# Kernel optimization log

Measured on AMD Instinct MI355X. Metric: run time of the kernel, lower is better.

The kernel has to match this reference:

```python
import math
import jax, jax.numpy as jnp
from jax import lax

D_MODEL = 4096
BATCH = 2
SEQ = 8192
DEPTH = 2

D_MIX = D_MODEL
HEAD_DIM = 128
ATTN_GROUPS = ((128, 1), (512, 4), (2048, 16))
ATTN_HEADS_PER_GROUP = 4
ATTN_HEADS = ATTN_HEADS_PER_GROUP * len(ATTN_GROUPS)
D_ATTN = ATTN_HEADS * HEAD_DIM
ATTN_BLOCK = 128
ROPE_THETA = 500000.0
ROPE_DIM = HEAD_DIM // 4
D_SSM = 1536
SSM_HEAD_DIM = 64
SSM_HEADS = D_SSM // SSM_HEAD_DIM
SSM_GROUPS = 4
SSM_STATE = 128
SSM_CONV = 4
SSM_CHUNK = 128
D_XBC = D_SSM + 2 * SSM_GROUPS * SSM_STATE
D_SC = D_MIX - D_ATTN - D_SSM
SC_CONV = 3
D_IN = 3 * D_ATTN + D_SSM + D_XBC + SSM_HEADS + 3 * D_SC
D_FF = 4 * D_MODEL
D_PLE = 256
DN_ALPHA = (2.0 * DEPTH) ** 0.25
DN_BETA = (8.0 * DEPTH) ** -0.25
LN_EPS = 1e-5
RMS_EPS = 1e-5


def layer_norm(x, g, b):
    xf = x.astype(jnp.float32)
    mu = jnp.mean(xf, axis=-1, keepdims=True)
    var = jnp.mean(jnp.square(xf - mu), axis=-1, keepdims=True)
    return ((xf - mu) * lax.rsqrt(var + LN_EPS) * g.astype(jnp.float32) + b.astype(jnp.float32)).astype(x.dtype)


def causal_dwconv(x, w, b=None):
    k_len, ch = w.shape
    y = lax.conv_general_dilated(x, w[:, None, :].astype(x.dtype), window_strides=(1,),
                                 padding=[(k_len - 1, 0)],
                                 dimension_numbers=('NWC', 'WIO', 'NWC'),
                                 feature_group_count=ch)
    if b is not None:
        y = y + b.astype(x.dtype)
    return y


def split_projection(u):
    sizes = (D_ATTN, D_ATTN, D_ATTN, D_SSM, D_XBC, SSM_HEADS, D_SC, D_SC, D_SC)
    offs = []
    acc = 0
    for s in sizes[:-1]:
        acc += s
        offs.append(acc)
    return jnp.split(u, offs, axis=-1)


def partial_rope(x, pos):
    half = ROPE_DIM // 2
    inv_freq = ROPE_THETA ** (-jnp.arange(half, dtype=jnp.float32) / half)
    ang = pos.astype(jnp.float32)[:, None] * inv_freq[None, :]
    cos = jnp.cos(ang)[None, :, None, :]
    sin = jnp.sin(ang)[None, :, None, :]
    x1 = x[..., :half].astype(jnp.float32)
    x2 = x[..., half:ROPE_DIM].astype(jnp.float32)
    rot = jnp.concatenate([x1 * cos - x2 * sin, x2 * cos + x1 * sin], axis=-1).astype(x.dtype)
    return jnp.concatenate([rot, x[..., ROPE_DIM:]], axis=-1)


def dilated_window_attention(q, k, v, window, dilation):
    bsz, s_len, n_h, d_h = q.shape
    n_back = window // dilation
    blk = ATTN_BLOCK
    assert n_back <= blk
    span = dilation * blk
    s_pad = -(-s_len // span) * span
    sub_len = s_pad // dilation
    n_blk = sub_len // blk

    def to_blocks(t):
        t = jnp.pad(t, ((0, 0), (0, s_pad - s_len), (0, 0), (0, 0)))
        t = t.reshape(bsz, sub_len, dilation, n_h, d_h).swapaxes(1, 2)
        return t.reshape(bsz, dilation, n_blk, blk, n_h, d_h)

    def with_prev(t):
        prev = jnp.pad(t, ((0, 0), (0, 0), (1, 0), (0, 0), (0, 0), (0, 0)))[:, :, :-1]
        return jnp.concatenate([prev, t], axis=3)

    qb = to_blocks(q)
    kb = with_prev(to_blocks(k))
    vb = with_prev(to_blocks(v))
    scores = jnp.einsum('brnqhd,brnkhd->brnhqk', qb, kb,
                        preferred_element_type=jnp.float32) * (d_h ** -0.5)
    qi = jnp.arange(blk)[:, None]
    ki = jnp.arange(2 * blk)[None, :]
    dist = blk + qi - ki
    first = jnp.arange(n_blk)[:, None, None] == 0
    valid = (dist >= 0) & (dist <= n_back) & ~(first & (ki < blk))
    scores = jnp.where(valid[None, None, :, None], scores, -jnp.inf)
    m = jnp.max(scores, axis=-1, keepdims=True)
    w = jnp.exp(scores - m)
    den = jnp.sum(w, axis=-1, keepdims=True)
    o = jnp.einsum('brnhqk,brnkhd->brnqhd', w, vb.astype(jnp.float32)) / jnp.swapaxes(den, 3, 4)
    lse = jnp.swapaxes((m + jnp.log(den))[..., 0], 3, 4)

    def from_blocks(t):
        rest = t.shape[4:]
        t = t.reshape(bsz, dilation, sub_len, *rest).swapaxes(1, 2)
        return t.reshape(bsz, s_pad, *rest)[:, :s_len]

    return from_blocks(o).astype(q.dtype), from_blocks(lse)


def dilated_attention_mixer(q, k, v, pos):
    bsz, s_len, _ = q.shape
    q = partial_rope(q.reshape(bsz, s_len, ATTN_HEADS, HEAD_DIM), pos)
    k = partial_rope(k.reshape(bsz, s_len, ATTN_HEADS, HEAD_DIM), pos)
    v = v.reshape(bsz, s_len, ATTN_HEADS, HEAD_DIM)
    outs, lses = [], []
    for g, (window, dil) in enumerate(ATTN_GROUPS):
        hs = slice(g * ATTN_HEADS_PER_GROUP, (g + 1) * ATTN_HEADS_PER_GROUP)
        o, l = dilated_window_attention(q[:, :, hs], k[:, :, hs], v[:, :, hs], window, dil)
        outs.append(o)
        lses.append(l)
    mix_w = jax.nn.softmax(jnp.stack(lses, axis=2), axis=2)
    o = jnp.stack(outs, axis=2).astype(jnp.float32) * mix_w[..., None]
    return o.reshape(bsz, s_len, D_ATTN).astype(q.dtype)


def ssd_chunked(x, dt, a, b_in, c_in):
    bsz, s_len, n_h, hd = x.shape
    n_g, n_s = b_in.shape[2], b_in.shape[3]
    hpg = n_h // n_g
    q_len = SSM_CHUNK
    n_c = s_len // q_len
    xdt = (x.astype(jnp.float32) * dt[..., None]).reshape(bsz, n_c, q_len, n_g, hpg, hd)
    adt = (dt * a).reshape(bsz, n_c, q_len, n_g, hpg)
    bc = b_in.astype(jnp.float32).reshape(bsz, n_c, q_len, n_g, n_s)
    cc = c_in.astype(jnp.float32).reshape(bsz, n_c, q_len, n_g, n_s)
    a_cs = jnp.cumsum(adt, axis=2)
    seg = a_cs[:, :, :, None] - a_cs[:, :, None, :]
    causal = jnp.tril(jnp.ones((q_len, q_len), dtype=bool))[:, :, None, None]
    decay = jnp.exp(jnp.where(causal, seg, -jnp.inf))
    cb = jnp.einsum('bclgn,bcsgn->bclsg', cc, bc)
    y_diag = jnp.einsum('bclsg,bclsgj,bcsgjp->bclgjp', cb, decay, xdt)
    decay_to_end = jnp.exp(a_cs[:, :, -1:] - a_cs)
    states = jnp.einsum('bcsgn,bcsgj,bcsgjp->bcgjpn', bc, decay_to_end, xdt)
    chunk_decay = jnp.exp(a_cs[:, :, -1])

    def step(h, inp):
        st, dec = inp
        return h * dec[..., None, None] + st, h

    h0 = jnp.zeros((bsz, n_g, hpg, hd, n_s), jnp.float32)
    _, prev = lax.scan(step, h0, (states.swapaxes(0, 1), chunk_decay.swapaxes(0, 1)))
    prev = prev.swapaxes(0, 1)
    y_off = jnp.einsum('bclgn,bcgjpn,bclgj->bclgjp', cc, prev, jnp.exp(a_cs))
    return (y_diag + y_off).reshape(bsz, s_len, n_h, hd)


def ssd_mixer(z, xbc, dt_raw, conv_w, conv_b, dt_bias, a_log, d_skip, norm_w):
    bsz, s_len, _ = z.shape
    xbc = jax.nn.silu(causal_dwconv(xbc, conv_w, conv_b))
    xs, bs, cs = jnp.split(xbc, [D_SSM, D_SSM + SSM_GROUPS * SSM_STATE], axis=-1)
    xs = xs.reshape(bsz, s_len, SSM_HEADS, SSM_HEAD_DIM)
    bs = bs.reshape(bsz, s_len, SSM_GROUPS, SSM_STATE)
    cs = cs.reshape(bsz, s_len, SSM_GROUPS, SSM_STATE)
    dt = jax.nn.softplus(dt_raw.astype(jnp.float32) + dt_bias.astype(jnp.float32))
    a = -jnp.exp(a_log.astype(jnp.float32))
    y = ssd_chunked(xs, dt, a, bs, cs) + d_skip.astype(jnp.float32)[:, None] * xs.astype(jnp.float32)
    y = y.reshape(bsz, s_len, D_SSM) * jax.nn.silu(z.astype(jnp.float32))
    yg = y.reshape(bsz, s_len, SSM_GROUPS, D_SSM // SSM_GROUPS)
    yg = yg * lax.rsqrt(jnp.mean(jnp.square(yg), axis=-1, keepdims=True) + RMS_EPS)
    return (yg.reshape(bsz, s_len, D_SSM) * norm_w.astype(jnp.float32)).astype(z.dtype)


def short_conv_mixer(b_gate, c_gate, h, conv_w):
    return b_gate * causal_dwconv(c_gate * h, conv_w)


def setup_inputs(seed: int = 0) -> dict:
    key = jax.random.key(seed)
    ks = jax.random.split(key, 24)
    f32 = jnp.float32
    nrm = lambda k, shape, scale: jax.random.normal(k, shape, f32) * scale
    x = nrm(ks[0], (BATCH, SEQ, D_MODEL), 1.0)
    p = nrm(ks[1], (DEPTH, BATCH, SEQ, D_PLE), 1.0)
    w_in = nrm(ks[2], (DEPTH, D_MODEL, D_IN), D_MODEL ** -0.5)
    ssm_conv_w = nrm(ks[3], (DEPTH, SSM_CONV, D_XBC), SSM_CONV ** -0.5)
    ssm_conv_b = nrm(ks[4], (DEPTH, D_XBC), 0.02)
    dt0 = jnp.exp(jax.random.uniform(ks[5], (DEPTH, SSM_HEADS), f32,
                                     minval=math.log(1e-3), maxval=math.log(1e-1)))
    ssm_dt_bias = dt0 + jnp.log(-jnp.expm1(-dt0))
    ssm_a_log = jnp.log(jax.random.uniform(ks[6], (DEPTH, SSM_HEADS), f32, minval=1.0, maxval=16.0))
    ssm_d = 1.0 + nrm(ks[7], (DEPTH, SSM_HEADS), 0.1)
    ssm_norm_w = 1.0 + nrm(ks[8], (DEPTH, D_SSM), 0.1)
    sc_conv_w = nrm(ks[9], (DEPTH, SC_CONV, D_SC), SC_CONV ** -0.5)
    w_out = nrm(ks[10], (DEPTH, D_MIX, D_MODEL), DN_BETA * D_MIX ** -0.5)
    ln1_g = 1.0 + nrm(ks[11], (DEPTH, D_MODEL), 0.05)
    ln1_b = nrm(ks[12], (DEPTH, D_MODEL), 0.02)
    w_up = nrm(ks[13], (DEPTH, D_MODEL, D_FF), D_MODEL ** -0.5)
    w_down = nrm(ks[14], (DEPTH, D_FF, D_MODEL), DN_BETA * D_FF ** -0.5)
    ln2_g = 1.0 + nrm(ks[15], (DEPTH, D_MODEL), 0.05)
    ln2_b = nrm(ks[16], (DEPTH, D_MODEL), 0.02)
    w_pe = nrm(ks[17], (DEPTH, D_PLE, D_MODEL), DN_BETA * D_PLE ** -0.5)
    w_gate = nrm(ks[18], (DEPTH, D_MODEL, D_MODEL), D_MODEL ** -0.5)
    ln3_g = 1.0 + nrm(ks[19], (DEPTH, D_MODEL), 0.05)
    ln3_b = nrm(ks[20], (DEPTH, D_MODEL), 0.02)
    return {'x': x, 'p': p, 'w_in': w_in, 'ssm_conv_w': ssm_conv_w, 'ssm_conv_b': ssm_conv_b,
            'ssm_dt_bias': ssm_dt_bias, 'ssm_a_log': ssm_a_log, 'ssm_d': ssm_d,
            'ssm_norm_w': ssm_norm_w, 'sc_conv_w': sc_conv_w, 'w_out': w_out,
# ... rest of the reference not shown
```

## Files before the change

### kernel.hip

```cpp
#ifndef EMU
#include <hip/hip_runtime.h>
#endif
#include <cstdio>
#include <cstdint>
#include <type_traits>

#ifndef CFG_BATCH
#define CFG_BATCH 2
#endif
#ifndef CFG_SEQ
#define CFG_SEQ 8192
#endif
#ifndef CFG_DM
#define CFG_DM 4096
#endif
#ifndef CFG_DFF
#define CFG_DFF 16384
#endif
#ifndef ONE_LAUNCH
#define ONE_LAUNCH 1
#endif

#ifdef EMU
#define LAS
#define GAS
#define WAIT_VM0() ((void)0)
#define WAIT_LGKM0() ((void)0)
#define WAVE_SYNC() emu::wave_barrier()
#define CFENCE() ((void)0)
#else
#define LAS __attribute__((address_space(3)))
#define GAS __attribute__((address_space(1)))
#define WAIT_VM0() asm volatile("s_waitcnt vmcnt(0)" ::: "memory")
#define WAIT_LGKM0() asm volatile("s_waitcnt lgkmcnt(0)" ::: "memory")
#define WAVE_SYNC() do { asm volatile("s_waitcnt lgkmcnt(0)" ::: "memory"); __builtin_amdgcn_wave_barrier(); asm volatile("" ::: "memory"); } while (0)
#define CFENCE() asm volatile("" ::: "memory")
#endif
#define DI __device__ __forceinline__
#ifndef ATT_FP8
#define ATT_FP8 1
#endif
#ifndef QKV_FP8
#define QKV_FP8 1
#endif
#ifndef UP_INT8
#define UP_INT8 3
#endif
#ifndef GATE_INT8
#define GATE_INT8 0
#endif
#ifndef GATE_FP8
#define GATE_FP8 1
#endif
#ifndef USE_NT
#define USE_NT 1
#endif
#if USE_NT
#define NT_LOAD(p) __builtin_nontemporal_load(p)
#else
#define NT_LOAD(p) (*(p))
#endif
#ifdef EMU
#define F8_PAD() ((void)0)
#else
#define F8_PAD() asm volatile("s_nop 15\n\ts_nop 15" ::: "memory")
#endif
#define PHASE_FN __device__ __forceinline__ void
#ifdef EMU
#define OPAQUE_V(x) ((void)0)
#define OPAQUE_S(x) ((void)0)
#else
#define OPAQUE_V(x) asm volatile("" : "+v"(x))
#define OPAQUE_S(x) asm volatile("" : "+s"(x))
#endif

namespace pg8 {
#define PG8_LAS LAS
typedef unsigned short bf16_t;
typedef short bf16x8 __attribute__((ext_vector_type(8)));
typedef float f32x4 __attribute__((ext_vector_type(4)));
typedef unsigned u32x4 __attribute__((ext_vector_type(4)));
typedef int i32x4_t __attribute__((ext_vector_type(4)));
// ... 225 lines not shown
#pragma unroll
            for (int b = 0; b < 2; ++b)
#pragma unroll
                for (int m = 0; m < 4; ++m)
#pragma unroll
                    for (int n = 0; n < 2; ++n) acc[a][b][m][n] = (acc_v){0, 0, 0, 0};
        cur = nxt; cA = nA; cB = nB; ++ui;
        if constexpr (ALIGN_EPI) { if (wr == 1) PG8_BAR; }
    }
    PG8_WAIT_V(0);
    if constexpr (!ALIGN_EPI) { if (wr == 0) PG8_BAR; }
    PG8_BAR;
    if constexpr (Epi::AFTER_DRAIN) { E.fused(acc, cur, wr, wc, fr, fq, lds, wid, lane); S.done(cur); }
#undef PG8_SA
#undef PG8_SB
#undef PG8_STAGE
#undef PG8_LDA
#undef PG8_LDB
#undef PG8_MMA
#undef PG8_WAIT_V
#undef PG8_WAIT_L
#undef PG8_BAR
#undef PG8_SCHED
}
}


constexpr int BATCH = CFG_BATCH, SEQ = CFG_SEQ, DM = CFG_DM, DFF = CFG_DFF, DEPTH = 2;
constexpr int M = BATCH * SEQ, NCH = SEQ / 128;
constexpr int DMIX = 4096, DPLE = 256, D_IN = 11800;
constexpr int NU = 12032;
constexpr int UQ = 0, UK = 1536, UV = 3072, UZ = 4608, UX = 6144, UB = 7680, UC = 8192, USB = 8704, USC = 9728, USH = 10752, UDT = 11776;
constexpr float LN_EPS = 1e-5f, RMS_EPS = 1e-5f, DN_ALPHA = 1.41421356237f, ATT_SCALE = 0.08838834764831845f;
static_assert(SEQ % 2048 == 0 && M % 256 == 0 && DM % 256 == 0 && DFF % 256 == 0 && DM <= DMIX, "shape");
constexpr int NQKV = 4608, NREST = NU - NQKV;
constexpr size_t WINB_OFF = (size_t)NQKV * DM;
DI int remap_u(int n) { return n < 8704 ? n : (n < 8728 ? UDT + (n - 8704) : n - 24); }

constexpr int CAT_PITCH = ATT_FP8 ? 3328 : 4096;
constexpr int CAT_SSM = ATT_FP8 ? 768 : 1536, CAT_SC = CAT_SSM + 1536;
constexpr int ATT_PITCH = ATT_FP8 ? 1536 : CAT_PITCH;
typedef pg8::bf16_t bf16;
typedef pg8::f32x4 f32x4;
typedef pg8::u32x4 u32x4;
typedef pg8::bf16x8 bf16x8;
typedef pg8::u32x2 u32x2;
typedef short s16x4 __attribute__((ext_vector_type(4)));

constexpr size_t al256(size_t x) { return (x + 255) & ~(size_t)255; }
constexpr size_t WS_CTL = 0, CTL_BYTES = 1u << 20;
constexpr size_t WS_WIN = WS_CTL + CTL_BYTES;
constexpr size_t WS_WOUT = WS_WIN + al256((size_t)NU * DM * 2);
constexpr size_t WS_WUP = WS_WOUT + al256((size_t)DM * DMIX * 2);
constexpr size_t WS_WDN = WS_WUP + al256((size_t)DFF * DM * 2);
constexpr size_t WS_WGT = WS_WDN + al256((size_t)DM * DFF * 2);
constexpr size_t WS_WPE = WS_WGT + al256((size_t)DM * DM * 2);
constexpr size_t WS_XB = WS_WPE + al256((size_t)DM * DPLE * 2);
constexpr size_t WS_XF = WS_XB + al256((size_t)M * DM * 2);
constexpr size_t WS_CAT = WS_XF + al256((size_t)M * DM * 2);
constexpr size_t WS_PB = WS_CAT + al256((size_t)M * DMIX * 2);
constexpr size_t WS_LSE = WS_PB + al256((size_t)DEPTH * M * DPLE * 2);
constexpr size_t WS_ROPE = WS_LSE + al256((size_t)M * 12 * 4);
constexpr size_t WS_CD = WS_ROPE + al256((size_t)SEQ * 32 * 4);
constexpr size_t WS_EMB = WS_CD + al256((size_t)BATCH * NCH * 24 * 4);
constexpr size_t WS_YS = WS_EMB + al256((size_t)M * DM * 2);
constexpr size_t WS_XC = WS_YS + al256((size_t)256 * 6 * 16 * 512 * 4);
constexpr size_t WS_PVB = WS_XC + al256((size_t)M * 2560 * 2);
constexpr size_t WS_X8 = WS_PVB + al256((size_t)BATCH * NCH * 24 * 8192 * 2);
constexpr size_t WS_SA = WS_X8 + al256((size_t)M * DM);
constexpr size_t WS_SW = WS_SA + al256((size_t)M * 4);
constexpr size_t WS_SWG = WS_SW + al256((size_t)DFF * 4);
constexpr size_t WS_ATT = WS_SWG + al256((size_t)DM * 4);
constexpr size_t WS_BIG = WS_ATT + al256((size_t)M * 1536 * 2);
constexpr size_t BIG_U_BYTES = al256((size_t)M * NU * 2), BIG_ST_BYTES = al256((size_t)BATCH * NCH * 24 * 64 * 128 * 4), BIG_H_BYTES = al256((size_t)M * DFF * 2);
constexpr size_t BIG_BYTES = (BIG_U_BYTES + BIG_ST_BYTES) > BIG_H_BYTES ? (BIG_U_BYTES + BIG_ST_BYTES) : BIG_H_BYTES;
constexpr size_t WS_END = WS_BIG + BIG_BYTES;

constexpr int RING_BYTES = 139264;
constexpr int MISC_OFF = RING_BYTES;
constexpr int LDS_BYTES = 147456;

DI float bf2f(unsigned short b) { return __uint_as_float(((unsigned)b) << 16); }
DI unsigned short f2bf(float f) { unsigned u = __float_as_uint(f); return (unsigned short)((u + 0x7fffu + ((u >> 16) & 1u)) >> 16); }
DI unsigned pk2(float lo, float hi) { return (unsigned)f2bf(lo) | ((unsigned)f2bf(hi) << 16); }
DI float rcp_f(float x) { return __builtin_amdgcn_rcpf(x); }
DI float silu_f(float x) { return x * rcp_f(1.f + __expf(-x)); }
DI float softplus_f(float x) { return (x > 0.f ? x : 0.f) + log1pf(__expf(-fabsf(x))); }
#ifdef EMU
DI bf16x8 tr_read2(const bf16* p_lo, const bf16* p_hi) { const emu_s16x4 a = emu_tr_read_b64(p_lo), b = emu_tr_read_b64(p_hi); return __builtin_shufflevector(a, b, 0, 1, 2, 3, 4, 5, 6, 7); }
#else
DI bf16x8 tr_read2(const LAS bf16* p_lo, const LAS bf16* p_hi) { s16x4 a, b;
    asm volatile("ds_read_b64_tr_b16 %0, %2\n\tds_read_b64_tr_b16 %1, %3\n\ts_waitcnt lgkmcnt(0)" : "=&v"(a), "=&v"(b) : "v"((unsigned)(size_t)p_lo), "v"((unsigned)(size_t)p_hi) : "memory");
    return __builtin_shufflevector(a, b, 0, 1, 2, 3, 4, 5, 6, 7); }
#endif
#ifdef EMU
DI float shfl_f(float v, int src) { return emu::shfl_idx(v, src); }
#else
DI float shfl_f(float v, int src) { return __int_as_float(__builtin_amdgcn_ds_bpermute(src << 2, __float_as_int(v))); }
#endif
#ifdef EMU
DI int bcast_lane0(int v) { return emu::shfl_idx(v, 0); }
#else
DI int bcast_lane0(int v) { return __builtin_amdgcn_readfirstlane(v); }
#endif
DI float wave_sum(float v, int lane) {
// ... 94 lines not shown
template <bool REMAP> DI void transpose_item(const float* W, int K, int N, bf16* WT, LAS float* scr, int item, int lane, int row_off = 0, int dpitch = 0, int koff = 0) {
    const int nblk = (N + 63) / 64, kb = item / nblk, nb = item % nblk, k0 = 64 * kb, n0 = 64 * nb;
    const int r4 = lane >> 4, c4 = lane & 15, nl = n0 + 4 * c4;
    f32x4 v[16];
#pragma unroll
    for (int i = 0; i < 16; ++i) v[i] = nl < N ? NT_LOAD((const f32x4*)(W + (size_t)(k0 + 4 * i + r4) * N + nl)) : (f32x4){0.f, 0.f, 0.f, 0.f};
#pragma unroll
    for (int i = 0; i < 16; ++i) { LAS float* d = scr + (4 * i + r4) * 65 + 4 * c4; d[0] = v[i][0]; d[1] = v[i][1]; d[2] = v[i][2]; d[3] = v[i][3]; }
    WAVE_SYNC();
#pragma unroll
    for (int j = 0; j < 8; ++j) { const int chunk = lane + 64 * j, nn = chunk >> 3, kc = chunk & 7, n = n0 + nn; const LAS float* s = scr + (8 * kc) * 65 + nn;
        u32x4 o; o.x = pk2(s[0 * 65], s[1 * 65]); o.y = pk2(s[2 * 65], s[3 * 65]); o.z = pk2(s[4 * 65], s[5 * 65]); o.w = pk2(s[6 * 65], s[7 * 65]);
        if (n < N) { const int row = (REMAP ? remap_u(n) : n) - row_off; *(u32x4*)(WT + (size_t)row * (dpitch ? dpitch : K) + k0 + koff + 8 * kc) = o; } }
    WAVE_SYNC();
}
DI unsigned pk4_fp8(float a, float b, float c, float d) { int w = 0; w = __builtin_amdgcn_cvt_pk_fp8_f32(a, b, w, false); w = __builtin_amdgcn_cvt_pk_fp8_f32(c, d, w, true); return (unsigned)w; }
DI void transpose_item_fp8(const float* W, int K, int N, unsigned char* WT8, LAS float* scr, int item, int lane, int dpitch = 0) {
    const int nblk = (N + 63) / 64, kb = item / nblk, nb = item % nblk, k0 = 64 * kb, n0 = 64 * nb;
    const int r4 = lane >> 4, c4 = lane & 15, nl = n0 + 4 * c4;
    f32x4 v[16];
#pragma unroll
    for (int i = 0; i < 16; ++i) v[i] = nl < N ? NT_LOAD((const f32x4*)(W + (size_t)(k0 + 4 * i + r4) * N + nl)) : (f32x4){0.f, 0.f, 0.f, 0.f};
#pragma unroll
    for (int i = 0; i < 16; ++i) { LAS float* d = scr + (4 * i + r4) * 65 + 4 * c4; d[0] = v[i][0]; d[1] = v[i][1]; d[2] = v[i][2]; d[3] = v[i][3]; }
    WAVE_SYNC();
#pragma unroll
    for (int j = 0; j < 4; ++j) { const int chunk = lane + 64 * j, nn = chunk >> 2, kc = chunk & 3, n = n0 + nn; const LAS float* s = scr + (16 * kc) * 65 + nn;
        u32x4 o;
#pragma unroll
        for (int e = 0; e < 4; ++e) o[e] = pk4_fp8(s[(4 * e) * 65] * 64.f, s[(4 * e + 1) * 65] * 64.f, s[(4 * e + 2) * 65] * 64.f, s[(4 * e + 3) * 65] * 64.f);
        if (n < N) *(u32x4*)(WT8 + (size_t)n * (dpitch ? dpitch : K) + k0 + 16 * kc) = o; }
    WAVE_SYNC();
}
DI void upq_strips(const float* W, int K, int N, signed char* WT8, float* sw_out, LAS unsigned char* lds, int BID, int GSZ, int wave, int lane) {
    LAS float* scr = (LAS float*)(lds + wave * 16640); LAS float* cmx = (LAS float*)(lds + 8 * 16640); LAS float* inv = cmx + 8 * 64;
    const int r4 = lane >> 4, c4 = lane & 15, ntile = K / 64;
    for (int s = BID; s < N / 64; s += GSZ) { const int n0 = 64 * s;
        f32x4 mx = {0.f, 0.f, 0.f, 0.f};
        for (int kb = wave; kb < ntile; kb += 16) {
            f32x4 v[2][16]; const bool two = kb + 8 < ntile;
#pragma unroll
            for (int i = 0; i < 16; ++i) { v[0][i] = *(const f32x4*)(W + (size_t)(64 * kb + 4 * i + r4) * N + n0 + 4 * c4); v[1][i] = two ? *(const f32x4*)(W + (size_t)(64 * (kb + 8) + 4 * i + r4) * N + n0 + 4 * c4) : (f32x4){0.f, 0.f, 0.f, 0.f}; }
#pragma unroll
            for (int i = 0; i < 16; ++i)
#pragma unroll
                for (int e = 0; e < 4; ++e) mx[e] = fmaxf(mx[e], fmaxf(fabsf(v[0][i][e]), fabsf(v[1][i][e]))); }
#pragma unroll
        for (int e = 0; e < 4; ++e) { mx[e] = fmaxf(mx[e], shfl_f(mx[e], lane ^ 16)); mx[e] = fmaxf(mx[e], shfl_f(mx[e], lane ^ 32)); }
        if (r4 == 0) { cmx[wave * 64 + 4 * c4] = mx[0]; cmx[wave * 64 + 4 * c4 + 1] = mx[1]; cmx[wave * 64 + 4 * c4 + 2] = mx[2]; cmx[wave * 64 + 4 * c4 + 3] = mx[3]; }
        __syncthreads();
        if (wave == 0) { float m = 0.f;
#pragma unroll
            for (int w = 0; w < 8; ++w) m = fmaxf(m, cmx[w * 64 + lane]);
            m = fmaxf(m, 1e-30f); inv[lane] = 127.f / m; sw_out[n0 + lane] = m * (1.f / 127.f); }
        __syncthreads();
        f32x4 v[16];
#pragma unroll
        for (int i = 0; i < 16; ++i) v[i] = *(const f32x4*)(W + (size_t)(64 * wave + 4 * i + r4) * N + n0 + 4 * c4);
        for (int kb = wave; kb < ntile; kb += 8) { const int k0 = 64 * kb;
#pragma unroll
            for (int i = 0; i < 16; ++i) { LAS float* d = scr + (4 * i + r4) * 65 + 4 * c4; d[0] = v[i][0]; d[1] = v[i][1]; d[2] = v[i][2]; d[3] = v[i][3]; }
            if (kb + 8 < ntile) {
#pragma unroll
                for (int i = 0; i < 16; ++i) v[i] = *(const f32x4*)(W + (size_t)(k0 + 512 + 4 * i + r4) * N + n0 + 4 * c4); }
            WAVE_SYNC();
#pragma unroll
            for (int j = 0; j < 4; ++j) { const int chunk = lane + 64 * j, nn = chunk >> 2, kc = chunk & 3; const LAS float* sp = scr + (16 * kc) * 65 + nn; const float iv = inv[nn];
                u32x4 o;
#pragma unroll
                for (int e = 0; e < 4; ++e) { unsigned w = 0;
#pragma unroll
                    for (int b = 0; b < 4; ++b) w |= ((unsigned)(__float2int_rn(sp[(4 * e + b) * 65] * iv) & 0xff)) << (8 * b);
                    o[e] = w; }
                *(u32x4*)(WT8 + (size_t)(n0 + nn) * K + k0 + 16 * kc) = o; }
            WAVE_SYNC(); }
        __syncthreads();
    }
}
PHASE_FN phase_weights(unsigned char* wsarg, int L, LAS unsigned char* lds, int qsel = 0) {
    int BID = blockIdx.x, GSZ = ld_grid(); OPAQUE_S(BID); OPAQUE_S(GSZ); OPAQUE_S(lds);
    unsigned char* const WSQ = ld_ws(wsarg);
    int tid_o = threadIdx.x; OPAQUE_V(tid_o);
    const int tid = tid_o, lane = tid & 63, wave = __builtin_amdgcn_readfirstlane(tid >> 6);
    LAS float* scr = (LAS float*)(lds + wave * 16640);
    const int gw = BID * 8 + wave, NGW = GSZ * 8;
    unsigned char* ws = WSQ;
    const float* win = inp(lds, I_WIN) + (size_t)L * DM * D_IN; const float* wout = inp(lds, I_WOUT) + (size_t)L * DMIX * DM; const float* wup = inp(lds, I_WUP) + (size_t)L * DM * DFF;
    const float* wdn = inp(lds, I_WDN) + (size_t)L * DFF * DM; const float* wgt = inp(lds, I_WGT) + (size_t)L * DM * DM; const float* wpe = inp(lds, I_WPE) + (size_t)L * DPLE * DM;
    constexpr int I_1 = (DM / 64) * ((D_IN + 63) / 64), I_2 = (DMIX / 64) * (DM / 64), I_3 = (DM / 64) * (DFF / 64), I_4 = (DFF / 64) * (DM / 64), I_5 = (DM / 64) * (DM / 64), I_6 = (DPLE / 64) * (DM / 64);
    static_assert(8 * 16640 + 8 * 64 * 4 + 256 <= RING_BYTES && D_IN % 4 == 0 && DM % 64 == 0 && DFF % 64 == 0, "weights phase tiles");
    constexpr int NIT = I_1 + I_2 + I_3 + I_4 + I_5 + I_6;
    if ((UP_INT8 >> L) & 1) upq_strips(wup, DM, DFF, (signed char*)(ws + WS_WUP), (float*)(ws + WS_SW), lds, BID, GSZ, wave, lane);
    if (GATE_INT8) upq_strips(wgt, DM, DM, (signed char*)(ws + WS_WGT), (float*)(ws + WS_SWG), lds, (BID + GSZ / 2) % GSZ, GSZ, wave, lane);
    unsigned* qctr = (unsigned*)(ws + WS_CTL) + 12288 + 64 * (2 * L + (int)(qsel & 1)); (void)gw; (void)NGW;
    for (;;) { unsigned c0 = 0; if (lane == 0) c0 = __hip_atomic_fetch_add(qctr, 16u, __ATOMIC_RELAXED, __HIP_MEMORY_SCOPE_AGENT);
      c0 = (unsigned)bcast_lane0((int)c0); if (c0 >= (unsigned)NIT) break;
      for (int it = (int)c0; it < (int)c0 + 16 && it < NIT; ++it) {
        int r = it;
        if (r < I_1) { if (QKV_FP8) { if (r % ((D_IN + 63) / 64) < NQKV / 64) transpose_item_fp8(win, DM, D_IN, ws + WS_WIN, scr, r, lane); else transpose_item<true>(win, DM, D_IN, (bf16*)(ws + WS_WIN + WINB_OFF), scr, r, lane, NQKV); }
                       else transpose_item<true>(win, DM, D_IN, (bf16*)(ws + WS_WIN), scr, r, lane); continue; } r -= I_1;
        if (r < I_2) { if (ATT_FP8) { if (r / (DM / 64) < 1536 / 64) transpose_item_fp8(wout, DMIX, DM, ws + WS_WOUT, scr, r, lane, CAT_PITCH * 2); else transpose_item<false>(wout, DMIX, DM, (bf16*)(ws + WS_WOUT), scr, r, lane, 0, CAT_PITCH, -768); }
                       else transpose_item<false>(wout, DMIX, DM, (bf16*)(ws + WS_WOUT), scr, r, lane); continue; } r -= I_2;
        if (r < I_3) { if (!((UP_INT8 >> L) & 1)) transpose_item<false>(wup, DM, DFF, (bf16*)(ws + WS_WUP), scr, r, lane); continue; } r -= I_3;
        if (r < I_4) { transpose_item<false>(wdn, DFF, DM, (bf16*)(ws + WS_WDN), scr, r, lane); continue; } r -= I_4;
        if (r < I_5) { if (GATE_INT8) {} else if (GATE_FP8) transpose_item_fp8(wgt, DM, DM, ws + WS_WGT, scr, r, lane); else transpose_item<false>(wgt, DM, DM, (bf16*)(ws + WS_WGT), scr, r, lane); continue; } r -= I_5;
        transpose_item<false>(wpe, DPLE, DM, (bf16*)(ws + WS_WPE), scr, r, lane);
      } }
    const size_t gt = (size_t)BID * 512 + tid, GT = (size_t)GSZ * 512;
    if (L == 0) {
        { u32x4* z = QKV_FP8 ? (u32x4*)((bf16*)(ws + WS_WIN + WINB_OFF) + (size_t)(D_IN - NQKV) * DM) : (u32x4*)((bf16*)(ws + WS_WIN) + (size_t)D_IN * DM); const size_t n16 = (size_t)(NU - D_IN) * DM / 8; for (size_t i = gt; i < n16; i += GT) z[i] = (u32x4){0u, 0u, 0u, 0u}; }
        { const f32x4* x4 = (const f32x4*)inp(lds, I_X); u32x2* o = (u32x2*)(ws + WS_XB); unsigned* o8 = (unsigned*)(ws + WS_X8); for (size_t i = gt; i < (size_t)M * DM / 4; i += GT) { const f32x4 v = x4[i]; u32x2 w; w.x = pk2(v[0], v[1]); w.y = pk2(v[2], v[3]); o[i] = w; if (QKV_FP8) o8[i] = pk4_fp8(v[0], v[1], v[2], v[3]); } }
        { const f32x4* p4 = (const f32x4*)inp(lds, I_P); u32x2* o = (u32x2*)(ws + WS_PB); for (size_t i = gt; i < (size_t)DEPTH * M * DPLE / 4; i += GT) { const f32x4 v = p4[i]; u32x2 w; w.x = pk2(v[0], v[1]); w.y = pk2(v[2], v[3]); o[i] = w; } }
        { float* rt = (float*)(ws + WS_ROPE); for (size_t i = gt; i < (size_t)SEQ * 16; i += GT) { const int pos = (int)(i >> 4), k = (int)(i & 15);
            const float inv = exp2f(-(float)k * (18.931568569324174f / 16.0f)); const float ang = (float)pos * inv; rt[pos * 32 + k] = cosf(ang); rt[pos * 32 + 16 + k] = sinf(ang); } }
    }
}

PHASE_FN phase_rope(unsigned char* wsarg, LAS unsigned char* lds) {
    int BID = blockIdx.x, GSZ = ld_grid(); OPAQUE_S(BID); OPAQUE_S(GSZ); OPAQUE_S(lds);
    unsigned char* const WSQ = ld_ws(wsarg);
    bf16* U = (bf16*)(WSQ + WS_BIG); const float* rt = (const float*)(WSQ + WS_ROPE);
    int tid_o = threadIdx.x; OPAQUE_V(tid_o);
    const size_t gt = (size_t)BID * 512 + tid_o, GT = (size_t)GSZ * 512;
    for (size_t i = gt; i < (size_t)M * 24; i += GT) {
        const int m = (int)(i / 24), hh = (int)(i % 24), pos = m % SEQ;
        bf16* p = U + (size_t)m * NU + (hh < 12 ? UQ + hh * 128 : UK + (hh - 12) * 128);
        const float* cs = rt + pos * 32;
#pragma unroll
        for (int h2 = 0; h2 < 2; ++h2) { u32x4 a = *(u32x4*)(p + 8 * h2), bq = *(u32x4*)(p + 16 + 8 * h2);
#pragma unroll
            for (int w = 0; w < 4; ++w) { const int k = h2 * 8 + w * 2; const unsigned xa = a[w], xb = bq[w];
                const float x1l = __uint_as_float(xa << 16), x1h = __uint_as_float(xa & 0xffff0000u), x2l = __uint_as_float(xb << 16), x2h = __uint_as_float(xb & 0xffff0000u);
// ... 327 lines not shown
                    for (int e = 0; e < 8; ++e) { const int s = 32 * ks2 + (e < 4 ? 4 * q + e : 16 + 4 * q + (e - 4)); const float cbv_ = e < 4 ? c0[e & 3] : c1[e & 3];
                        const float gv = cbv_ * __expf(fminf(acs_l - ACS[s * 8 + j], 0.f)) * (float)min(max(l_a - s + 1, 0), 1) + ddt * (float)(1 - min(abs(l_a - s), 1)); afr[e] = (short)f2bf(gv); }
#pragma unroll
                    for (int pb = 0; pb < 4; ++pb) { const LAS bf16* p0 = XI + (32 * ks2 + 4 * q + (li >> 2)) * XI_STRIDE + 16 * pb + 4 * (li & 3);
                        const bf16x8 bfr = tr_read2(p0, p0 + 16 * XI_STRIDE); acc[pb] = __builtin_amdgcn_mfma_f32_16x16x32_bf16(afr, bfr, acc[pb], 0, 0, 0); } } }
#pragma unroll
            for (int pb = 0; pb < 4; ++pb)
#pragma unroll
                for (int r = 0; r < 4; ++r) { const float y = acc[pb][r] * silu_f(bf2f(zr[pb * 4 + r]));
                    YS[(j * 16 + pb * 4 + r) * 512] = y; ssq[r] += y * y; }
            __syncthreads();
        }
#pragma unroll
        for (int r = 0; r < 4; ++r) { float s = ssq[r]; s += shfl_f(s, lane ^ 1); s += shfl_f(s, lane ^ 2); s += shfl_f(s, lane ^ 4); s += shfl_f(s, lane ^ 8); ssq[r] = __builtin_amdgcn_rsqf(s * (1.f / 384.f) + RMS_EPS); }
#pragma unroll 1
        for (int j = 0; j < 6; ++j)
#pragma unroll
            for (int pb = 0; pb < 4; ++pb)
#pragma unroll
                for (int r = 0; r < 4; ++r) { const int l = 16 * wave + 4 * q + r, ch = (g * 6 + j) * 64 + 16 * pb + li; CAT[(size_t)(m0 + l) * CAT_PITCH + CAT_SSM + ch] = f2bf(YS[(j * 16 + pb * 4 + r) * 512] * ssq[r] * nw[ch]); }
    }
}

static_assert(DM % 1024 == 0, "phase_resln: DM must be a multiple of 1024");
template <bool GATE> PHASE_FN phase_resln(unsigned char* wsarg, float* outarg, int L, int which, LAS unsigned char* lds, bool dry = false) {
    unsigned char* const WSQ = ld_ws(wsarg);
    const float* x32 = (L == 0 && which == 0) ? inp(lds, I_X) : nullptr;
    bf16* xb = (bf16*)(WSQ + WS_XB); const bf16* fb = (const bf16*)(WSQ + WS_XF); const bf16* emb = (const bf16*)(WSQ + WS_EMB);
    float* out32 = (L == DEPTH - 1 && which == 2 && !dry) ? ld_out(outarg) : nullptr; bf16* xo = dry ? (bf16*)(WSQ + WS_CAT) : xb;
    const float* gam = inp(lds, which == 0 ? I_L1G : (which == 1 ? I_L2G : I_L3G)) + (size_t)L * DM; const float* bet = inp(lds, which == 0 ? I_L1B : (which == 1 ? I_L2B : I_L3B)) + (size_t)L * DM;
    int BID = blockIdx.x, GSZ = ld_grid(); OPAQUE_S(BID); OPAQUE_S(GSZ);
    int tid_o = threadIdx.x; OPAQUE_V(tid_o);
    const int lane = tid_o & 63, wave = __builtin_amdgcn_readfirstlane(tid_o >> 6), pair = wave >> 1, half = wave & 1;
    const bool q8 = (((which == 0) && ((UP_INT8 >> L) & 1)) || ((which == 1) && GATE_INT8)) && !dry;
    LAS float* RS = (LAS float*)lds; LAS float* RQ = RS + 8;
    constexpr int NJ = DM / 1024;
    const int niter = (M + 4 * GSZ - 1) / (4 * GSZ);
    for (int itn = 0; itn < niter; ++itn) {
        const int m = (itn * GSZ + BID) * 4 + pair; const bool live = m < M;
        float v[NJ][8]; float s = 0.f;
        if (live) {
#pragma unroll
        for (int j = 0; j < NJ; ++j) { const size_t o = (size_t)m * DM + (size_t)((half * NJ + j) * 64 + lane) * 8;
            float xv[8];
            if (x32) { const f32x4 a = NT_LOAD((const f32x4*)(x32 + o)), b = NT_LOAD((const f32x4*)(x32 + o + 4)); xv[0] = a[0]; xv[1] = a[1]; xv[2] = a[2]; xv[3] = a[3]; xv[4] = b[0]; xv[5] = b[1]; xv[6] = b[2]; xv[7] = b[3]; }
            else { const u32x4 a = NT_LOAD((const u32x4*)(xb + o));
#pragma unroll
                for (int k = 0; k < 4; ++k) { xv[2 * k] = __uint_as_float(a[k] << 16); xv[2 * k + 1] = __uint_as_float(a[k] & 0xffff0000u); } }
            const u32x4 f = NT_LOAD((const u32x4*)(fb + o)); float fv[8];
#pragma unroll
            for (int k = 0; k < 4; ++k) { fv[2 * k] = __uint_as_float(f[k] << 16); fv[2 * k + 1] = __uint_as_float(f[k] & 0xffff0000u); }
            if (GATE) { const u32x4 e = NT_LOAD((const u32x4*)(emb + o));
#pragma unroll
                for (int k = 0; k < 4; ++k) { fv[2 * k] = __uint_as_float(e[k] << 16) * rcp_f(1.f + __expf(-fv[2 * k])); fv[2 * k + 1] = __uint_as_float(e[k] & 0xffff0000u) * rcp_f(1.f + __expf(-fv[2 * k + 1])); } }
#pragma unroll
            for (int k = 0; k < 8; ++k) { v[j][k] = DN_ALPHA * xv[k] + fv[k]; s += v[j][k]; } }
        }
        s = wave_sum(s, lane); if (lane == 0) RS[pair * 2 + half] = s;
        __syncthreads();
        const float mean = (RS[pair * 2] + RS[pair * 2 + 1]) * (1.f / DM); float s2 = 0.f;
        if (live) {
#pragma unroll
        for (int j = 0; j < NJ; ++j)
#pragma unroll
            for (int k = 0; k < 8; ++k) { v[j][k] -= mean; s2 += v[j][k] * v[j][k]; }
        }
        s2 = wave_sum(s2, lane); if (lane == 0) RQ[pair * 2 + half] = s2;
        __syncthreads();
        const float rstd = __builtin_amdgcn_rsqf((RQ[pair * 2] + RQ[pair * 2 + 1]) * (1.f / DM) + LN_EPS);
        float ymax = 0.f;
        if (live) {
#pragma unroll
        for (int j = 0; j < NJ; ++j) { const size_t c = (size_t)((half * NJ + j) * 64 + lane) * 8, o = (size_t)m * DM + c;
            const f32x4 g0 = *(const f32x4*)(gam + c), g1 = *(const f32x4*)(gam + c + 4), b0 = *(const f32x4*)(bet + c), b1 = *(const f32x4*)(bet + c + 4);
            float y[8];
#pragma unroll
            for (int k = 0; k < 4; ++k) { y[k] = v[j][k] * rstd * g0[k] + b0[k]; y[4 + k] = v[j][4 + k] * rstd * g1[k] + b1[k]; }
            if (out32) { *(f32x4*)(out32 + o) = (f32x4){y[0], y[1], y[2], y[3]}; *(f32x4*)(out32 + o + 4) = (f32x4){y[4], y[5], y[6], y[7]}; }
            else { u32x4 w; w.x = pk2(y[0], y[1]); w.y = pk2(y[2], y[3]); w.z = pk2(y[4], y[5]); w.w = pk2(y[6], y[7]); *(u32x4*)(xo + o) = w;
                   if ((GATE_FP8 && !GATE_INT8 && which == 1) || (QKV_FP8 && which == 2)) { u32x2 w8; w8.x = pk4_fp8(y[0], y[1], y[2], y[3]); w8.y = pk4_fp8(y[4], y[5], y[6], y[7]); *(u32x2*)(WSQ + WS_X8 + o) = w8; } }
            if (q8) {
#pragma unroll
                for (int k = 0; k < 8; ++k) { v[j][k] = y[k]; ymax = fmaxf(ymax, fabsf(y[k])); } } }
        }
        if (q8) {
            ymax = wave_max(ymax, lane); if (lane == 0) RS[16 + pair * 2 + half] = ymax;
            __syncthreads();
            const float rmx = fmaxf(fmaxf(RS[16 + pair * 2], RS[16 + pair * 2 + 1]), 1e-30f), iv = 127.f / rmx;
            if (live) {
#pragma unroll
                for (int j = 0; j < NJ; ++j) { const size_t o = (size_t)m * DM + (size_t)((half * NJ + j) * 64 + lane) * 8; u32x2 w8;
                    unsigned a = 0, b = 0;
#pragma unroll
                    for (int k = 0; k < 4; ++k) { a |= ((unsigned)(__float2int_rn(v[j][k] * iv) & 0xff)) << (8 * k); b |= ((unsigned)(__float2int_rn(v[j][4 + k] * iv) & 0xff)) << (8 * k); }
                    w8.x = a; w8.y = b; *(u32x2*)(WSQ + WS_X8 + o) = w8; }
                if (half == 0 && lane == 0) ((float*)(WSQ + WS_SA))[m] = rmx * (1.f / 127.f); }
        }
    }
    __syncthreads();
}

constexpr int PH_PER_LAYER = 13, N_PHASES = DEPTH * PH_PER_LAYER;
#ifndef REP_G3
#define REP_G3 1
#endif
#ifndef REP_G4
#define REP_G4 1
#endif
#ifndef REP_SCAN
#define REP_SCAN 1
#endif
#ifndef REP_MISC
#define REP_MISC 1
#endif
#ifndef REP_BAR
#define REP_BAR 1
#endif
#ifndef GEMM_ALIGN
#define GEMM_ALIGN true
#endif
#ifndef GEMM_SP2
#define GEMM_SP2 true
#endif
#ifndef REP_GEMM
#define REP_GEMM 1
#endif
#ifndef ATTN_NAIVE
#define ATTN_NAIVE 0
// ... 8 lines not shown
#define REP_ATT 1
#endif
#ifndef REP_SSD1
#define REP_SSD1 1
#endif
#ifndef REP_SSD3
#define REP_SSD3 1
#endif
#ifndef REP_SC
#define REP_SC 1
#endif
#ifndef PHASE_MASK
#define PHASE_MASK 0x1fff
#endif
#if ONE_LAUNCH && !defined(EMU)
#define IN(k) ((PHASE_MASK >> (((k) % PH_PER_LAYER))) & 1)
#define SEAM(k) do { if ((k) + 1 < N_PHASES) { XcdBarrier b_; b_.bar = (unsigned*)(ld_ws(P.ws) + WS_CTL) + 4096; b_.x = xb_xcc_id(); b_.st = (volatile LAS unsigned*)(lds + MISC_OFF) + 8; for (int rb_ = 0; rb_ < REP_BAR; ++rb_) xcd_barrier(b_); } } while (0)
#else
#define IN(k) (((PHASE_MASK >> (((k) % PH_PER_LAYER))) & 1) && P.ph_lo <= (k) && (k) < P.ph_hi)
#define SEAM(k) do { if (IN(k) && IN((k) + 1)) { XcdBarrier b_; b_.bar = (unsigned*)(ld_ws(P.ws) + WS_CTL) + 4096; b_.x = xb_xcc_id(); b_.st = (volatile LAS unsigned*)(lds + MISC_OFF) + 8; xcd_barrier(b_); } } while (0)
#endif
template <int L> DI void layer_program(const Params& P, LAS unsigned char* lds) {
    {
        constexpr int pb = L * PH_PER_LAYER;
#define WSP unsigned char* const ws = ld_ws(P.ws); (void)ws
#define GEMM_PHASE(EPI, A_, B_, N_, K_, ...) GEMM_PHASE_R(0, 0, EPI, A_, B_, N_, K_, __VA_ARGS__)
#define GEMM_PHASE_X(F8_, EPI, A_, B_, N_, K_, ...) GEMM_PHASE_R(F8_, 0, EPI, A_, B_, N_, K_, __VA_ARGS__)
#define GEMM_PHASE_R(F8_, ROT_, EPI, A_, B_, N_, K_, ...) do { pg8::Gemm g{(const bf16*)(A_), (const bf16*)(B_), M, (N_), (K_)}; int bid_ = blockIdx.x, gsz_ = ld_grid(); if (ROT_) bid_ = (bid_ + gsz_ / 2) % gsz_; OPAQUE_S(bid_); OPAQUE_S(gsz_); auto lds_ = lds; OPAQUE_S(lds_); pg8::StaticOrder S; S.init(M, (N_), gsz_, bid_); \
            EPI E{__VA_ARGS__}; for (int rep = 0; rep < REP_GEMM; ++rep) pg8::gemm_phase<EPI, pg8::StaticOrder, GEMM_ALIGN, GEMM_SP2, F8_>(lds_, g, S, E); } while (0)
        if (IN(pb + 0)) for (int rep = 0; rep < REP_W; ++rep) phase_weights(P.ws, L, lds, rep);
        SEAM(pb + 0);
        if (IN(pb + 1)) { WSP;
            if (QKV_FP8) { GEMM_PHASE_X(1, pg8::EpiBf16<2>, ws + WS_X8, ws + WS_WIN, NQKV, DM / 2, (bf16*)(ws + WS_BIG), NU);
                           GEMM_PHASE_R(0, 1, pg8::EpiBf16<0>, ws + WS_XB, ws + WS_WIN + WINB_OFF, NREST, DM, (bf16*)(ws + WS_BIG) + NQKV, NU); }
            else GEMM_PHASE(pg8::EpiBf16<0>, ws + WS_XB, ws + WS_WIN, NU, DM, (bf16*)(ws + WS_BIG), NU); }
        SEAM(pb + 1);
        if (IN(pb + 2)) { phase_rope(P.ws, lds); for (int rm_ = 0; rm_ < REP_MISC; ++rm_) { phase_conv(P.ws, L, lds); WSP; GEMM_PHASE(pg8::EpiBf16<0>, (const bf16*)(ws + WS_PB) + (size_t)L * M * DPLE, ws + WS_WPE, DM, DPLE, (bf16*)(ws + WS_EMB), DM); } }
        SEAM(pb + 2);
        if (IN(pb + 3)) { for (int rep = 0; rep < REP_SSD1; ++rep) phase_ssd_states(P.ws, L, lds); for (int rep = 0; rep < REP_ATT; ++rep) { if (ATTN_NAIVE) phase_attn_naive(P.ws, lds); else phase_attn_mfma(P.ws, lds); } for (int rep = 0; rep < REP_SC; ++rep) phase_shortconv(P.ws, L, lds); }
        SEAM(pb + 3);
        if (IN(pb + 4)) { for (int rs_ = 0; rs_ < REP_SCAN; ++rs_) phase_ssd_scan(P.ws, rs_ + 1 < REP_SCAN); phase_attn_mix(P.ws); }
        SEAM(pb + 4);
        if (IN(pb + 5)) for (int rep = 0; rep < REP_SSD3; ++rep) phase_ssd_out(P.ws, L, lds);
        SEAM(pb + 5);
        if (IN(pb + 6)) { WSP; if (ATT_FP8) GEMM_PHASE_X(3, pg8::EpiBf16<0>, ws + WS_CAT, ws + WS_WOUT, DM, CAT_PITCH, (bf16*)(ws + WS_XF), DM);
            else GEMM_PHASE(pg8::EpiBf16<0>, ws + WS_CAT, ws + WS_WOUT, DM, DMIX, (bf16*)(ws + WS_XF), DM); }
        SEAM(pb + 6);
        if (IN(pb + 7)) for (int rep = 0; rep < REP_LN; ++rep) phase_resln<false>(P.ws, P.out, L, 0, lds, rep + 1 < REP_LN);
        SEAM(pb + 7);
        if (IN(pb + 8)) for (int r3_ = 0; r3_ < REP_G3; ++r3_) { WSP; if constexpr ((UP_INT8 >> L) & 1) GEMM_PHASE_X(2, pg8::EpiI8<1>, ws + WS_X8, ws + WS_WUP, DFF, DM / 2, (bf16*)(ws + WS_BIG), DFF, (const float*)(ws + WS_SA), (const float*)(ws + WS_SW));
            else GEMM_PHASE(pg8::EpiBf16<1>, ws + WS_XB, ws + WS_WUP, DFF, DM, (bf16*)(ws + WS_BIG), DFF); }
        SEAM(pb + 8);
        if (IN(pb + 9)) for (int r4_ = 0; r4_ < REP_G4; ++r4_) { WSP; GEMM_PHASE(pg8::EpiBf16<0>, ws + WS_BIG, ws + WS_WDN, DM, DFF, (bf16*)(ws + WS_XF), DM); }
        SEAM(pb + 9);
        if (IN(pb + 10)) for (int rep = 0; rep < REP_LN; ++rep) phase_resln<false>(P.ws, P.out, L, 1, lds, rep + 1 < REP_LN);
        SEAM(pb + 10);
        if (IN(pb + 11)) { WSP; if (GATE_INT8) GEMM_PHASE_X(2, pg8::EpiI8<0>, ws + WS_X8, ws + WS_WGT, DM, DM / 2, (bf16*)(ws + WS_XF), DM, (const float*)(ws + WS_SA), (const float*)(ws + WS_SWG));
            else if (GATE_FP8) GEMM_PHASE_X(true, pg8::EpiBf16<2>, ws + WS_X8, ws + WS_WGT, DM, DM / 2, (bf16*)(ws + WS_XF), DM);
            else GEMM_PHASE(pg8::EpiBf16<0>, ws + WS_XB, ws + WS_WGT, DM, DM, (bf16*)(ws + WS_XF), DM); }
        SEAM(pb + 11);
        if (IN(pb + 12)) for (int rep = 0; rep < REP_LN; ++rep) phase_resln<true>(P.ws, P.out, L, 2, lds, rep + 1 < REP_LN);
        SEAM(pb + 12);
#undef WSP
#undef GEMM_PHASE
#undef GEMM_PHASE_X
#undef GEMM_PHASE_R
    }
// ... 49 lines not shown
```

Baseline: 10.40 ms.

## Quantize layer-1 input projection non-QKV columns and gate GEMM to int8

Adds an int8 path for the non-QKV part of layer 1's input projection. The weights are quantized per column with remapped layout, and activations are quantized per row in the preceding LayerNorm pass into a separate buffer. It also turns on the existing int8 path for the gate GEMM by default. The aim is to halve operand bytes and use the faster int8 MFMA rate, at the cost of extra quantization work and reduced accuracy.

```diff
diff --git a/kernel.hip b/kernel.hip
--- a/kernel.hip
+++ b/kernel.hip
@@ -37,6 +37,9 @@
 #define CFENCE() asm volatile("" ::: "memory")
 #endif
 #define DI __device__ __forceinline__
+#ifndef IN_INT8
+#define IN_INT8 2
+#endif
 #ifndef ATT_FP8
 #define ATT_FP8 1
 #endif
@@ -47,7 +50,7 @@
 #define UP_INT8 3
 #endif
 #ifndef GATE_INT8
-#define GATE_INT8 0
+#define GATE_INT8 1
 #endif
 #ifndef GATE_FP8
 #define GATE_FP8 1
@@ -339,6 +342,7 @@
 constexpr int NU = 12032;
 constexpr int UQ = 0, UK = 1536, UV = 3072, UZ = 4608, UX = 6144, UB = 7680, UC = 8192, USB = 8704, USC = 9728, USH = 10752, UDT = 11776;
 constexpr float LN_EPS = 1e-5f, RMS_EPS = 1e-5f, DN_ALPHA = 1.41421356237f, ATT_SCALE = 0.08838834764831845f;
+static_assert((IN_INT8 & 1) == 0 && (!IN_INT8 || QKV_FP8), "IN_INT8: layer 1 only, on top of the QKV_FP8 split");
 static_assert(SEQ % 2048 == 0 && M % 256 == 0 && DM % 256 == 0 && DFF % 256 == 0 && DM <= DMIX, "shape");
 constexpr int NQKV = 4608, NREST = NU - NQKV;
 constexpr size_t WINB_OFF = (size_t)NQKV * DM;
@@ -377,7 +381,9 @@
 constexpr size_t WS_SA = WS_X8 + al256((size_t)M * DM);
 constexpr size_t WS_SW = WS_SA + al256((size_t)M * 4);
 constexpr size_t WS_SWG = WS_SW + al256((size_t)DFF * 4);
-constexpr size_t WS_ATT = WS_SWG + al256((size_t)DM * 4);
+constexpr size_t WS_SWI = WS_SWG + al256((size_t)DM * 4);
+constexpr size_t WS_X8I = WS_SWI + al256((size_t)(NU - 4608) * 4);
+constexpr size_t WS_ATT = WS_X8I + al256((size_t)M * DM);
 constexpr size_t WS_BIG = WS_ATT + al256((size_t)M * 1536 * 2);
 constexpr size_t BIG_U_BYTES = al256((size_t)M * NU * 2), BIG_ST_BYTES = al256((size_t)BATCH * NCH * 24 * 64 * 128 * 4), BIG_H_BYTES = al256((size_t)M * DFF * 2);
 constexpr size_t BIG_BYTES = (BIG_U_BYTES + BIG_ST_BYTES) > BIG_H_BYTES ? (BIG_U_BYTES + BIG_ST_BYTES) : BIG_H_BYTES;
@@ -538,15 +544,16 @@
         if (n < N) *(u32x4*)(WT8 + (size_t)n * (dpitch ? dpitch : K) + k0 + 16 * kc) = o; }
     WAVE_SYNC();
 }
-DI void upq_strips(const float* W, int K, int N, signed char* WT8, float* sw_out, LAS unsigned char* lds, int BID, int GSZ, int wave, int lane) {
+template <bool WIN> DI void upq_strips(const float* W, int K, int N, signed char* WT8, float* sw_out, LAS unsigned char* lds, int BID, int GSZ, int wave, int lane) {
     LAS float* scr = (LAS float*)(lds + wave * 16640); LAS float* cmx = (LAS float*)(lds + 8 * 16640); LAS float* inv = cmx + 8 * 64;
     const int r4 = lane >> 4, c4 = lane & 15, ntile = K / 64;
-    for (int s = BID; s < N / 64; s += GSZ) { const int n0 = 64 * s;
+    const int nstrip = WIN ? (D_IN - NQKV + 63) / 64 : N / 64;
+    for (int s = BID; s < nstrip; s += GSZ) { const int n0 = WIN ? NQKV + 64 * s : 64 * s; const bool cok = !WIN || (n0 + 4 * c4 < D_IN);
         f32x4 mx = {0.f, 0.f, 0.f, 0.f};
         for (int kb = wave; kb < ntile; kb += 16) {
             f32x4 v[2][16]; const bool two = kb + 8 < ntile;
 #pragma unroll
-            for (int i = 0; i < 16; ++i) { v[0][i] = *(const f32x4*)(W + (size_t)(64 * kb + 4 * i + r4) * N + n0 + 4 * c4); v[1][i] = two ? *(const f32x4*)(W + (size_t)(64 * (kb + 8) + 4 * i + r4) * N + n0 + 4 * c4) : (f32x4){0.f, 0.f, 0.f, 0.f}; }
+            for (int i = 0; i < 16; ++i) { v[0][i] = cok ? *(const f32x4*)(W + (size_t)(64 * kb + 4 * i + r4) * N + n0 + 4 * c4) : (f32x4){0.f, 0.f, 0.f, 0.f}; v[1][i] = (two && cok) ? *(const f32x4*)(W + (size_t)(64 * (kb + 8) + 4 * i + r4) * N + n0 + 4 * c4) : (f32x4){0.f, 0.f, 0.f, 0.f}; }
 #pragma unroll
             for (int i = 0; i < 16; ++i)
 #pragma unroll
@@ -558,17 +565,17 @@
         if (wave == 0) { float m = 0.f;
 #pragma unroll
             for (int w = 0; w < 8; ++w) m = fmaxf(m, cmx[w * 64 + lane]);
-            m = fmaxf(m, 1e-30f); inv[lane] = 127.f / m; sw_out[n0 + lane] = m * (1.f / 127.f); }
+            m = fmaxf(m, 1e-30f); inv[lane] = 127.f / m; if (!WIN) sw_out[n0 + lane] = m * (1.f / 127.f); else if (n0 + lane < D_IN) sw_out[remap_u(n0 + lane) - NQKV] = m * (1.f / 127.f); }
         __syncthreads();
         f32x4 v[16];
 #pragma unroll
-        for (int i = 0; i < 16; ++i) v[i] = *(const f32x4*)(W + (size_t)(64 * wave + 4 * i + r4) * N + n0 + 4 * c4);
+        for (int i = 0; i < 16; ++i) v[i] = cok ? *(const f32x4*)(W + (size_t)(64 * wave + 4 * i + r4) * N + n0 + 4 * c4) : (f32x4){0.f, 0.f, 0.f, 0.f};
         for (int kb = wave; kb < ntile; kb += 8) { const int k0 = 64 * kb;
 #pragma unroll
             for (int i = 0; i < 16; ++i) { LAS float* d = scr + (4 * i + r4) * 65 + 4 * c4; d[0] = v[i][0]; d[1] = v[i][1]; d[2] = v[i][2]; d[3] = v[i][3]; }
             if (kb + 8 < ntile) {
 #pragma unroll
-                for (int i = 0; i < 16; ++i) v[i] = *(const f32x4*)(W + (size_t)(k0 + 512 + 4 * i + r4) * N + n0 + 4 * c4); }
+                for (int i = 0; i < 16; ++i) v[i] = cok ? *(const f32x4*)(W + (size_t)(k0 + 512 + 4 * i + r4) * N + n0 + 4 * c4) : (f32x4){0.f, 0.f, 0.f, 0.f}; }
             WAVE_SYNC();
 #pragma unroll
             for (int j = 0; j < 4; ++j) { const int chunk = lane + 64 * j, nn = chunk >> 2, kc = chunk & 3; const LAS float* sp = scr + (16 * kc) * 65 + nn; const float iv = inv[nn];
@@ -578,7 +585,7 @@
 #pragma unroll
                     for (int b = 0; b < 4; ++b) w |= ((unsigned)(__float2int_rn(sp[(4 * e + b) * 65] * iv) & 0xff)) << (8 * b);
                     o[e] = w; }
-                *(u32x4*)(WT8 + (size_t)(n0 + nn) * K + k0 + 16 * kc) = o; }
+                if (!WIN) *(u32x4*)(WT8 + (size_t)(n0 + nn) * K + k0 + 16 * kc) = o; else if (n0 + nn < D_IN) *(u32x4*)(WT8 + (size_t)(remap_u(n0 + nn) - NQKV) * K + k0 + 16 * kc) = o; }
             WAVE_SYNC(); }
         __syncthreads();
     }
@@ -596,14 +603,17 @@
     constexpr int I_1 = (DM / 64) * ((D_IN + 63) / 64), I_2 = (DMIX / 64) * (DM / 64), I_3 = (DM / 64) * (DFF / 64), I_4 = (DFF / 64) * (DM / 64), I_5 = (DM / 64) * (DM / 64), I_6 = (DPLE / 64) * (DM / 64);
     static_assert(8 * 16640 + 8 * 64 * 4 + 256 <= RING_BYTES && D_IN % 4 == 0 && DM % 64 == 0 && DFF % 64 == 0, "weights phase tiles");
     constexpr int NIT = I_1 + I_2 + I_3 + I_4 + I_5 + I_6;
-    if ((UP_INT8 >> L) & 1) upq_strips(wup, DM, DFF, (signed char*)(ws + WS_WUP), (float*)(ws + WS_SW), lds, BID, GSZ, wave, lane);
-    if (GATE_INT8) upq_strips(wgt, DM, DM, (signed char*)(ws + WS_WGT), (float*)(ws + WS_SWG), lds, (BID + GSZ / 2) % GSZ, GSZ, wave, lane);
+    if ((IN_INT8 >> L) & 1) { upq_strips<true>(win, DM, D_IN, (signed char*)(ws + WS_WIN + WINB_OFF), (float*)(ws + WS_SWI), lds, (BID + GSZ / 4) % GSZ, GSZ, wave, lane);
+        { u32x4* z = (u32x4*)(ws + WS_WIN + WINB_OFF + (size_t)(D_IN - NQKV) * DM); const size_t n16 = (size_t)(NU - D_IN) * DM / 16; for (size_t i = (size_t)BID * 512 + tid; i < n16; i += (size_t)GSZ * 512) z[i] = (u32x4){0u, 0u, 0u, 0u};
+          float* zs = (float*)(ws + WS_SWI) + (D_IN - NQKV); for (int i = BID * 512 + tid; i < NU - D_IN; i += GSZ * 512) zs[i] = 0.f; } }
+    if ((UP_INT8 >> L) & 1) upq_strips<false>(wup, DM, DFF, (signed char*)(ws + WS_WUP), (float*)(ws + WS_SW), lds, BID, GSZ, wave, lane);
+    if (GATE_INT8) upq_strips<false>(wgt, DM, DM, (signed char*)(ws + WS_WGT), (float*)(ws + WS_SWG), lds, (BID + GSZ / 2) % GSZ, GSZ, wave, lane);
     unsigned* qctr = (unsigned*)(ws + WS_CTL) + 12288 + 64 * (2 * L + (int)(qsel & 1)); (void)gw; (void)NGW;
     for (;;) { unsigned c0 = 0; if (lane == 0) c0 = __hip_atomic_fetch_add(qctr, 16u, __ATOMIC_RELAXED, __HIP_MEMORY_SCOPE_AGENT);
       c0 = (unsigned)bcast_lane0((int)c0); if (c0 >= (unsigned)NIT) break;
       for (int it = (int)c0; it < (int)c0 + 16 && it < NIT; ++it) {
         int r = it;
-        if (r < I_1) { if (QKV_FP8) { if (r % ((D_IN + 63) / 64) < NQKV / 64) transpose_item_fp8(win, DM, D_IN, ws + WS_WIN, scr, r, lane); else transpose_item<true>(win, DM, D_IN, (bf16*)(ws + WS_WIN + WINB_OFF), scr, r, lane, NQKV); }
+        if (r < I_1) { if (QKV_FP8) { if (r % ((D_IN + 63) / 64) < NQKV / 64) transpose_item_fp8(win, DM, D_IN, ws + WS_WIN, scr, r, lane); else if (!((IN_INT8 >> L) & 1)) transpose_item<true>(win, DM, D_IN, (bf16*)(ws + WS_WIN + WINB_OFF), scr, r, lane, NQKV); }
                        else transpose_item<true>(win, DM, D_IN, (bf16*)(ws + WS_WIN), scr, r, lane); continue; } r -= I_1;
         if (r < I_2) { if (ATT_FP8) { if (r / (DM / 64) < 1536 / 64) transpose_item_fp8(wout, DMIX, DM, ws + WS_WOUT, scr, r, lane, CAT_PITCH * 2); else transpose_item<false>(wout, DMIX, DM, (bf16*)(ws + WS_WOUT), scr, r, lane, 0, CAT_PITCH, -768); }
                        else transpose_item<false>(wout, DMIX, DM, (bf16*)(ws + WS_WOUT), scr, r, lane); continue; } r -= I_2;
@@ -997,7 +1007,8 @@
     int BID = blockIdx.x, GSZ = ld_grid(); OPAQUE_S(BID); OPAQUE_S(GSZ);
     int tid_o = threadIdx.x; OPAQUE_V(tid_o);
     const int lane = tid_o & 63, wave = __builtin_amdgcn_readfirstlane(tid_o >> 6), pair = wave >> 1, half = wave & 1;
-    const bool q8 = (((which == 0) && ((UP_INT8 >> L) & 1)) || ((which == 1) && GATE_INT8)) && !dry;
+    const bool q8 = (((which == 0) && ((UP_INT8 >> L) & 1)) || ((which == 1) && GATE_INT8) || ((which == 2) && L + 1 < DEPTH && ((IN_INT8 >> (L + 1)) & 1))) && !dry;
+    unsigned char* const q8dst = WSQ + (which == 2 ? WS_X8I : WS_X8);
     LAS float* RS = (LAS float*)lds; LAS float* RQ = RS + 8;
     constexpr int NJ = DM / 1024;
     const int niter = (M + 4 * GSZ - 1) / (4 * GSZ);
@@ -1058,7 +1069,7 @@
                     unsigned a = 0, b = 0;
 #pragma unroll
                     for (int k = 0; k < 4; ++k) { a |= ((unsigned)(__float2int_rn(v[j][k] * iv) & 0xff)) << (8 * k); b |= ((unsigned)(__float2int_rn(v[j][4 + k] * iv) & 0xff)) << (8 * k); }
-                    w8.x = a; w8.y = b; *(u32x2*)(WSQ + WS_X8 + o) = w8; }
+                    w8.x = a; w8.y = b; *(u32x2*)(q8dst + o) = w8; }
                 if (half == 0 && lane == 0) ((float*)(WSQ + WS_SA))[m] = rmx * (1.f / 127.f); }
         }
     }
@@ -1133,7 +1144,8 @@
         SEAM(pb + 0);
         if (IN(pb + 1)) { WSP;
             if (QKV_FP8) { GEMM_PHASE_X(1, pg8::EpiBf16<2>, ws + WS_X8, ws + WS_WIN, NQKV, DM / 2, (bf16*)(ws + WS_BIG), NU);
-                           GEMM_PHASE_R(0, 1, pg8::EpiBf16<0>, ws + WS_XB, ws + WS_WIN + WINB_OFF, NREST, DM, (bf16*)(ws + WS_BIG) + NQKV, NU); }
+                           if constexpr ((IN_INT8 >> L) & 1) GEMM_PHASE_R(2, 1, pg8::EpiI8<0>, ws + WS_X8I, ws + WS_WIN + WINB_OFF, NREST, DM / 2, (bf16*)(ws + WS_BIG) + NQKV, NU, (const float*)(ws + WS_SA), (const float*)(ws + WS_SWI));
+                           else GEMM_PHASE_R(0, 1, pg8::EpiBf16<0>, ws + WS_XB, ws + WS_WIN + WINB_OFF, NREST, DM, (bf16*)(ws + WS_BIG) + NQKV, NU); }
             else GEMM_PHASE(pg8::EpiBf16<0>, ws + WS_XB, ws + WS_WIN, NU, DM, (bf16*)(ws + WS_BIG), NU); }
         SEAM(pb + 1);
         if (IN(pb + 2)) { phase_rope(P.ws, lds); for (int rm_ = 0; rm_ < REP_MISC; ++rm_) { phase_conv(P.ws, L, lds); WSP; GEMM_PHASE(pg8::EpiBf16<0>, (const bf16*)(ws + WS_PB) + (size_t)L * M * DPLE, ws + WS_WPE, DM, DPLE, (bf16*)(ws + WS_EMB), DM); } }
```

Result: faster. 10.20 ms (-2.0%).
